# Performance work log

Hardware: AMD Instinct MI355X
Metric: run time of the kernel (lower is better)

Reference implementation:

```python
import jax, jax.numpy as jnp
from jax import lax
import numpy as np

D_MODEL = 1024
BATCH = 8
SEQ = 4096
DEPTH = 2
DEC_BATCH = 4
DEC_SEQ = 8192

HEAD_DIM = 64
N_ATTN_HEADS = 8
ATTN_WIDTH = N_ATTN_HEADS * HEAD_DIM
DILATED_PATTERNS = ((128, 1), (512, 4), (2048, 16))
ROT_DIM = HEAD_DIM // 4
ROPE_THETA = 500000.0
N_DN_HEADS = 4
DN_HEAD_DIM = 128
DN_WIDTH = N_DN_HEADS * DN_HEAD_DIM
CHUNK = 64
CONV_K = 5
D_FF = 2816
IN_WIDTH = 3 * ATTN_WIDTH + 4 * DN_WIDTH + 4 * N_DN_HEADS
MIX_WIDTH = ATTN_WIDTH + DN_WIDTH
N_MOD = 9
EPS = 1e-6


def _rmsnorm(x, w):
    xf = x.astype(jnp.float32)
    y = xf * lax.rsqrt(jnp.mean(xf * xf, axis=-1, keepdims=True) + EPS)
    return (y * w.astype(jnp.float32)).astype(x.dtype)


def _l2norm(x):
    return x * lax.rsqrt(jnp.sum(x * x, axis=-1, keepdims=True) + EPS)


def _partial_rope(x):
    S = x.shape[1]
    half = ROT_DIM // 2
    inv = ROPE_THETA ** (-jnp.arange(half, dtype=jnp.float32) / half)
    ang = jnp.arange(S, dtype=jnp.float32)[:, None] * inv[None, :]
    cos = jnp.cos(ang)[None, :, None, :]
    sin = jnp.sin(ang)[None, :, None, :]
    xr = x[..., :ROT_DIM].astype(jnp.float32)
    x1, x2 = xr[..., :half], xr[..., half:]
    rot = jnp.concatenate([x1 * cos - x2 * sin, x2 * cos + x1 * sin], axis=-1).astype(x.dtype)
    return jnp.concatenate([rot, x[..., ROT_DIM:]], axis=-1)


def _dilated_window_attn(q, k, v, dilation, radius):
    B, S, H, Dh = q.shape
    L = S // dilation
    G = B * dilation

    def to_sub(t):
        return t.reshape(B, L, dilation, H, Dh).transpose(0, 2, 1, 3, 4).reshape(G, L, H, Dh)

    qs, ks, vs = to_sub(q), to_sub(k), to_sub(v)
    nb = -(-L // radius)
    Lp = nb * radius
    qb = jnp.pad(qs, ((0, 0), (0, Lp - L), (0, 0), (0, 0))).reshape(G, nb, radius, H, Dh)

    def kblocks(t):
        tp = jnp.pad(t, ((0, 0), (radius, Lp - L + radius), (0, 0), (0, 0))).reshape(G, nb + 2, radius, H, Dh)
        return jnp.concatenate([tp[:, :-2], tp[:, 1:-1], tp[:, 2:]], axis=2)

    kb, vb = kblocks(ks), kblocks(vs)
    qpos = np.arange(nb)[:, None] * radius + np.arange(radius)[None, :]
    kpos = np.arange(nb)[:, None] * radius - radius + np.arange(3 * radius)[None, :]
    valid = ((kpos[:, None, :] >= 0) & (kpos[:, None, :] < L)
             & (np.abs(qpos[:, :, None] - kpos[:, None, :]) <= radius))

    scores = jnp.einsum('gnqhd,gnkhd->gnhqk', qb, kb).astype(jnp.float32) * (Dh ** -0.5)
    scores = jnp.where(valid[None, :, None], scores, -1e30)
    m = jnp.max(scores, axis=-1, keepdims=True)
    p = jnp.exp(scores - m)
    denom = jnp.sum(p, axis=-1, keepdims=True)
    o = jnp.einsum('gnhqk,gnkhd->gnhqd', p, vb.astype(jnp.float32)) / denom
    lse = (m + jnp.log(denom))[..., 0]

    o = o.transpose(0, 1, 3, 2, 4).reshape(G, Lp, H, Dh)[:, :L]
    o = o.reshape(B, dilation, L, H, Dh).transpose(0, 2, 1, 3, 4).reshape(B, S, H, Dh)
    lse = lse.transpose(0, 1, 3, 2).reshape(G, Lp, H)[:, :L]
    lse = lse.reshape(B, dilation, L, H).transpose(0, 2, 1, 3).reshape(B, S, H)
    return o, lse


def _short_conv(x, w):
    S = x.shape[1]
    pad = CONV_K // 2
    xp = jnp.pad(x, ((0, 0), (pad, pad), (0, 0)))
    y = xp[:, 0:S] * w[0]
    for j in range(1, CONV_K):
        y = y + xp[:, j:j + S] * w[j]
    return jax.nn.silu(y)


def _gated_delta_chunked(q, k, v, g, beta):
    B, S, H, Dk = q.shape
    Dv = v.shape[-1]
    N = S // CHUNK

    def chunks(t):
        return t.reshape(B, N, CHUNK, H, t.shape[-1]).transpose(1, 0, 3, 2, 4)

    qc, kc, vc = chunks(q), chunks(k), chunks(v)
    gc = jnp.cumsum(g.reshape(B, N, CHUNK, H).transpose(1, 0, 3, 2), axis=-1)
    bc = beta.reshape(B, N, CHUNK, H).transpose(1, 0, 3, 2)
    lower = np.tril(np.ones((CHUNK, CHUNK), dtype=bool))
    strict = np.tril(np.ones((CHUNK, CHUNK), dtype=bool), -1)
    decay = jnp.exp(jnp.where(lower, gc[..., :, None] - gc[..., None, :], -jnp.inf))
    kbeta = kc * bc[..., None]
    A = jnp.where(strict, jnp.einsum('nbhid,nbhjd->nbhij', kbeta, kc) * decay, 0.0)
    eye = jnp.eye(CHUNK, dtype=jnp.float32)
    T = lax.linalg.triangular_solve(eye + A, jnp.broadcast_to(eye, A.shape), left_side=True, lower=True)
    u = T @ (vc * bc[..., None])
    w = T @ (kbeta * jnp.exp(gc)[..., None])
    qk = jnp.einsum('nbhid,nbhjd->nbhij', qc, kc) * decay

    def step(state, xs):
        q_i, k_i, u_i, w_i, qk_i, g_i = xs
        v_new = u_i - w_i @ state
        o = (q_i * jnp.exp(g_i)[..., None]) @ state + qk_i @ v_new
        g_last = g_i[..., -1]
        k_dec = k_i * jnp.exp(g_last[..., None] - g_i)[..., None]
        state = state * jnp.exp(g_last)[..., None, None] + jnp.einsum('bhcd,bhce->bhde', k_dec, v_new)
        return state, o

    state0 = jnp.zeros((B, H, Dk, Dv), jnp.float32)
    _, o = lax.scan(step, state0, (qc, kc, u, w, qk, gc))
    return o.transpose(1, 0, 3, 2, 4).reshape(B, S, H, Dv)


def _mixer(h, w_in, conv_w, a_log, dt_bias, dn_norm, w_out):
    B, S, _ = h.shape
    proj = h @ w_in
    aq, ak, av, dn_qkv, z, a, b = jnp.split(
        proj, [ATTN_WIDTH, 2 * ATTN_WIDTH, 3 * ATTN_WIDTH, 3 * ATTN_WIDTH + 3 * DN_WIDTH,
               3 * ATTN_WIDTH + 4 * DN_WIDTH, 3 * ATTN_WIDTH + 4 * DN_WIDTH + 2 * N_DN_HEADS], axis=-1)

    aq = _partial_rope(aq.reshape(B, S, N_ATTN_HEADS, HEAD_DIM))
    ak = _partial_rope(ak.reshape(B, S, N_ATTN_HEADS, HEAD_DIM))
    av = av.reshape(B, S, N_ATTN_HEADS, HEAD_DIM)
    outs, lses = [], []
    for window, dil in DILATED_PATTERNS:
        o_g, lse_g = _dilated_window_attn(aq, ak, av, dil, window // (2 * dil))
        outs.append(o_g)
        lses.append(lse_g)
    wts = jax.nn.softmax(jnp.stack(lses, axis=0), axis=0)
    attn = jnp.sum(wts[..., None] * jnp.stack(outs, axis=0), axis=0)
    attn = attn.reshape(B, S, ATTN_WIDTH).astype(h.dtype)

    qkv = _short_conv(dn_qkv, conv_w).astype(jnp.float32)
    dq, dk, dv = jnp.split(qkv, 3, axis=-1)
    dq = _l2norm(dq.reshape(B, S, N_DN_HEADS, DN_HEAD_DIM)) * (DN_HEAD_DIM ** -0.5)
    dk = _l2norm(dk.reshape(B, S, N_DN_HEADS, DN_HEAD_DIM))
    dv = dv.reshape(B, S, N_DN_HEADS, DN_HEAD_DIM)
    a = a.astype(jnp.float32).reshape(B, S, 2, N_DN_HEADS)
    g = -jnp.exp(a_log.astype(jnp.float32)) * jax.nn.softplus(a + dt_bias.astype(jnp.float32))
    beta = jax.nn.sigmoid(b.astype(jnp.float32).reshape(B, S, 2, N_DN_HEADS))
    o_f = _gated_delta_chunked(dq, dk, dv, g[:, :, 0], beta[:, :, 0])
    flip = lambda t: jnp.flip(t, axis=1)
    o_b = flip(_gated_delta_chunked(flip(dq), flip(dk), flip(dv), flip(g[:, :, 1]), flip(beta[:, :, 1])))
    o = o_f + o_b
    zf = z.astype(jnp.float32).reshape(B, S, N_DN_HEADS, DN_HEAD_DIM)
    o = o * lax.rsqrt(jnp.mean(o * o, axis=-1, keepdims=True) + EPS) * dn_norm.astype(jnp.float32) * jax.nn.silu(zf)
    dn = o.reshape(B, S, DN_WIDTH).astype(h.dtype)

    return jnp.concatenate([attn, dn], axis=-1) @ w_out


def _swiglu(h, w_gate, w_up, w_down):
    return (jax.nn.silu(h @ w_gate) * (h @ w_up)) @ w_down


def _trunk(x, c, ada_w, ada_b, norm_ffn1, ffn1_w_gate, ffn1_w_up, ffn1_w_down, norm_mix, w_in, conv_w,
           a_log, dt_bias, dn_norm, w_out, norm_ffn2, ffn2_w_gate, ffn2_w_up, ffn2_w_down, norm_final):
    sc = jax.nn.silu(c)
    for l in range(DEPTH):
        mod = (sc @ ada_w[l] + ada_b[l])[:, None, :]
        sh1, sc1, gt1, sh2, sc2, gt2, sh3, sc3, gt3 = jnp.split(mod, N_MOD, axis=-1)
        h = _rmsnorm(x, norm_ffn1[l]) * (1 + sc1) + sh1
        x = x + 0.5 * gt1 * _swiglu(h, ffn1_w_gate[l], ffn1_w_up[l], ffn1_w_down[l])
        h = _rmsnorm(x, norm_mix[l]) * (1 + sc2) + sh2
        x = x + gt2 * _mixer(h, w_in[l], conv_w[l], a_log[l], dt_bias[l], dn_norm[l], w_out[l])
        h = _rmsnorm(x, norm_ffn2[l]) * (1 + sc3) + sh3
        x = x + 0.5 * gt3 * _swiglu(h, ffn2_w_gate[l], ffn2_w_up[l], ffn2_w_down[l])
    return _rmsnorm(x, norm_final)


def setup_inputs(seed: int = 0) -> dict:
    key = jax.random.key(seed)
    ks = jax.random.split(key, 24)
    f32 = jnp.float32
    D, F = D_MODEL, D_FF
    nrm = lambda k, shape, scale: jax.random.normal(k, shape, f32) * scale
    gain = lambda k, shape: 1.0 + 0.02 * jax.random.normal(k, shape, f32)
    dt = jnp.exp(jax.random.uniform(ks[13], (DEPTH, 2, N_DN_HEADS), f32, np.log(1e-3), np.log(1e-1)))
    return {
        "x_prompt": nrm(ks[0], (BATCH, SEQ, D), 1.0),
        "x_sample": nrm(ks[1], (DEC_BATCH, DEC_SEQ, D), 1.0),
        "c_prompt": nrm(ks[2], (BATCH, D), 1.0),
        "c_sample": nrm(ks[3], (DEC_BATCH, D), 1.0),
        "ada_w": nrm(ks[4], (DEPTH, D, N_MOD * D), D ** -0.5),
        "ada_b": nrm(ks[5], (DEPTH, N_MOD * D), 0.02),
        "norm_ffn1": gain(ks[6], (DEPTH, D)),
        "ffn1_w_gate": nrm(ks[7], (DEPTH, D, F), D ** -0.5),
        "ffn1_w_up": nrm(ks[8], (DEPTH, D, F), D ** -0.5),
        "ffn1_w_down": nrm(ks[9], (DEPTH, F, D), F ** -0.5),
        "norm_mix": gain(ks[10], (DEPTH, D)),
        "w_in": nrm(ks[11], (DEPTH, D, IN_WIDTH), D ** -0.5),
        "conv_w": nrm(ks[12], (DEPTH, CONV_K, 3 * DN_WIDTH), CONV_K ** -0.5),
        "a_log": jnp.log(jax.random.uniform(ks[14], (DEPTH, 2, N_DN_HEADS), f32, 1.0, 16.0)),
        "dt_bias": dt + jnp.log(-jnp.expm1(-dt)),
        "dn_norm": gain(ks[15], (DEPTH, DN_HEAD_DIM)),
        "w_out": nrm(ks[16], (DEPTH, MIX_WIDTH, D), MIX_WIDTH ** -0.5),
        "norm_ffn2": gain(ks[17], (DEPTH, D)),
        "ffn2_w_gate": nrm(ks[18], (DEPTH, D, F), D ** -0.5),
        "ffn2_w_up": nrm(ks[19], (DEPTH, D, F), D ** -0.5),
        "ffn2_w_down": nrm(ks[20], (DEPTH, F, D), F ** -0.5),
        "norm_final": gain(ks[21], (D,)),
    }


def reference(x_prompt, x_sample, c_prompt, c_sample, ada_w, ada_b, norm_ffn1, ffn1_w_gate, ffn1_w_up,
              ffn1_w_down, norm_mix, w_in, conv_w, a_log, dt_bias, dn_norm, w_out, norm_ffn2, ffn2_w_gate,
              ffn2_w_up, ffn2_w_down, norm_final):
    y_prompt = _trunk(x_prompt, c_prompt, ada_w, ada_b, norm_ffn1, ffn1_w_gate, ffn1_w_up, ffn1_w_down,
                      norm_mix, w_in, conv_w, a_log, dt_bias, dn_norm, w_out, norm_ffn2, ffn2_w_gate,
                      ffn2_w_up, ffn2_w_down, norm_final)
    y_sample = _trunk(x_sample, c_sample, ada_w, ada_b, norm_ffn1, ffn1_w_gate, ffn1_w_up, ffn1_w_down,
                      norm_mix, w_in, conv_w, a_log, dt_bias, dn_norm, w_out, norm_ffn2, ffn2_w_gate,
                      ffn2_w_up, ffn2_w_down, norm_final)
    return (y_prompt, y_sample)
```

## Files before the change

### kernel.hip

```cpp
#include <hip/hip_runtime.h>
#include <hip/hip_cooperative_groups.h>
#include <cstdio>
#include <cstdint>
namespace cg = cooperative_groups;
namespace pg8 {
#define PG8_LAS __attribute__((address_space(3)))
typedef unsigned short bf16_t;
typedef short bf16x8 __attribute__((ext_vector_type(8)));
typedef float f32x4 __attribute__((ext_vector_type(4)));
typedef unsigned u32x4 __attribute__((ext_vector_type(4)));
constexpr int BM = 256, BK = 64, HALF = 128, HTB = HALF * BK * 2  , STAGE_BYTES = 8 * HTB, NXCD = 8, WGM = 8;

__host__ __device__ __forceinline__ int lds_byte(int r, int c) { const int st = (r >> 4) * 2 + (c >> 5), rr = r & 15, cc = c & 31, ob = rr * 64 + cc * 2; return st * 1024 + (ob ^ (((ob >> 9) & 1) << 5)); }
__host__ __device__ __forceinline__ void stage_rc(int b, int& R, int& C) { const int st = b / 1024, sb = b % 1024, swz = sb ^ (((sb >> 9) & 1) << 5); R = (st >> 1) * 16 + swz / 64; C = (st & 1) * 32 + (swz % 64) / 2; }
__host__ __device__ __forceinline__ int perm32(int rho) { const int n = rho >> 4, i = rho & 15; return 8 * (i >> 2) + 4 * n + (i & 3); }

struct Unit { int pm, pn; };
struct Gemm { const bf16_t* A; const bf16_t* Bt; int M, N, K; };

struct StaticOrder {
    int nM, nN, nwg, G, c;
    __host__ __device__ void init(int M, int N, int G_, int c_) { nM = M / BM; nN = N / BM; nwg = nM * nN; G = G_; c = c_; }
    __host__ __device__ bool next(int i, Unit& u) const {
        const long L = (long)i * G + c; if (L >= nwg) return false;
// ... 168 lines not shown
            const bool last = (t == nt - 2);
            const char* a1 = cA + (size_t)(t + 1) * kstep;
            const char* a2 = last ? nA : cA + (size_t)(t + 2) * kstep; const char* b2 = last ? nB : cB + (size_t)(t + 2) * kstep;
            const char* a3 = a2 + kstep; const char* b3 = b2 + kstep;
            if (last && has_next) S.a_ready(nxt);
            if constexpr (SP2) {
            PG8_LDB(B0, 0, 0); PG8_LDB(B1, 0, 1); PG8_SCHED; PG8_LDA(At, 0, 0); PG8_STAGE(PG8_SA(1, 1), a1 + hstep, voffA);
            PG8_WAIT_V(8); PG8_WAIT_L(0); PG8_BAR; PG8_MMA(0, 0, At, B0); PG8_MMA(0, 1, At, B1); PG8_BAR; PG8_SCHED;
            PG8_LDA(At, 0, 1); PG8_STAGE(PG8_SB(0, 0), b2, voffB); PG8_STAGE(PG8_SB(0, 1), b2 + hstep, voffB); PG8_STAGE(PG8_SA(0, 0), a2, voffA);
            PG8_WAIT_V(8); PG8_WAIT_L(0); PG8_BAR; PG8_MMA(1, 0, At, B0); PG8_MMA(1, 1, At, B1); PG8_BAR; PG8_SCHED;
            PG8_LDB(B0, 1, 0); PG8_LDB(B1, 1, 1); PG8_SCHED; PG8_LDA(At, 1, 0); PG8_STAGE(PG8_SA(0, 1), a2 + hstep, voffA);
            PG8_WAIT_V(8); PG8_WAIT_L(0); PG8_BAR; PG8_MMA(0, 0, At, B0); PG8_MMA(0, 1, At, B1); PG8_BAR; PG8_SCHED;
            PG8_LDA(At, 1, 1); PG8_STAGE(PG8_SB(1, 0), b3, voffB); PG8_STAGE(PG8_SB(1, 1), b3 + hstep, voffB); PG8_STAGE(PG8_SA(1, 0), a3, voffA);
            PG8_WAIT_V(8); PG8_WAIT_L(0); PG8_BAR; PG8_MMA(1, 0, At, B0); PG8_MMA(1, 1, At, B1); PG8_BAR; PG8_SCHED;
            } else {
            PG8_LDB(B0, 0, 0); PG8_SCHED; PG8_LDA(At, 0, 0); PG8_STAGE(PG8_SA(1, 1), a1 + hstep, voffA);
            PG8_WAIT_L(8); PG8_BAR; PG8_WAIT_L(0); PG8_MMA(0, 0, At, B0); PG8_BAR; PG8_SCHED;
            PG8_LDB(B1, 0, 1); PG8_STAGE(PG8_SB(0, 0), b2, voffB);
            PG8_BAR; PG8_WAIT_L(0); PG8_MMA(0, 1, At, B1); PG8_BAR;
            PG8_LDA(At, 0, 1); PG8_STAGE(PG8_SA(0, 0), a2, voffA);
            PG8_BAR; PG8_WAIT_L(0); PG8_MMA(1, 0, At, B0); PG8_BAR; PG8_SCHED;
            PG8_STAGE(PG8_SB(0, 1), b2 + hstep, voffB);
            PG8_WAIT_V(6); PG8_BAR; PG8_MMA(1, 1, At, B1); PG8_BAR;
            PG8_LDB(B0, 1, 0); PG8_SCHED; PG8_LDA(At, 1, 0); PG8_STAGE(PG8_SA(0, 1), a2 + hstep, voffA);
            PG8_WAIT_L(8); PG8_BAR; PG8_WAIT_L(0); PG8_MMA(0, 0, At, B0); PG8_BAR; PG8_SCHED;
            PG8_LDB(B1, 1, 1); PG8_STAGE(PG8_SB(1, 0), b3, voffB);
            PG8_BAR; PG8_WAIT_L(0); PG8_MMA(0, 1, At, B1); PG8_BAR;
            PG8_LDA(At, 1, 1); PG8_STAGE(PG8_SA(1, 0), a3, voffA);
            PG8_BAR; PG8_WAIT_L(0); PG8_MMA(1, 0, At, B0); PG8_BAR; PG8_SCHED;
            PG8_STAGE(PG8_SB(1, 1), b3 + hstep, voffB);
            PG8_WAIT_V(6); PG8_BAR; PG8_MMA(1, 1, At, B1); PG8_BAR;
            }
        }
        if constexpr (ALIGN_EPI) { if (wr == 0) PG8_BAR; }
        if constexpr (!Epi::AFTER_DRAIN) { E(acc, cur, wr, wc, fr, fq); S.done(cur); }
        if (!has_next) break;
#pragma unroll
        for (int a = 0; a < 2; ++a)
#pragma unroll
            for (int b = 0; b < 2; ++b)
#pragma unroll
                for (int m = 0; m < 4; ++m)
#pragma unroll
                    for (int n = 0; n < 2; ++n) acc[a][b][m][n] = (f32x4){0.f, 0.f, 0.f, 0.f};
        cur = nxt; cA = nA; cB = nB; ++ui;
        if constexpr (ALIGN_EPI) { if (wr == 1) PG8_BAR; }
    }
    PG8_WAIT_V(0);
    if constexpr (!ALIGN_EPI) { if (wr == 0) PG8_BAR; }
    PG8_BAR;
    if constexpr (Epi::AFTER_DRAIN) { E.fused(acc, cur, wr, wc, fr, fq, lds, wid, lane); S.done(cur); }
#undef PG8_SA
#undef PG8_SB
#undef PG8_STAGE
#undef PG8_LDA
#undef PG8_LDB
#undef PG8_MMA
#undef PG8_WAIT_V
#undef PG8_WAIT_L
#undef PG8_BAR
#undef PG8_SCHED
}
}

#define LAS __attribute__((address_space(3)))
typedef unsigned short bf16;
typedef short bf16x8 __attribute__((ext_vector_type(8)));
typedef short s16x4 __attribute__((ext_vector_type(4)));
typedef float f32x4 __attribute__((ext_vector_type(4)));
typedef unsigned v4u __attribute__((ext_vector_type(4)));
typedef unsigned v2u __attribute__((ext_vector_type(2)));
#define MFMA16(a, b, c) __builtin_amdgcn_mfma_f32_16x16x32_bf16((a), (b), (c), 0, 0, 0)
#define CAT8(lo, hi) __builtin_shufflevector((lo), (hi), 0, 1, 2, 3, 4, 5, 6, 7)
#define LDS_WAIT() asm volatile("s_waitcnt lgkmcnt(0)" ::: "memory")

constexpr int D = 1024, FF = 2816, MH = 32768, NPROJ = 3840, INW = 3600;
constexpr float EPS = 1e-6f;
constexpr size_t MiB = 1u << 20;
constexpr size_t WS_MOD = 1 * MiB, WS_ROPE = 2 * MiB;
constexpr size_t WS_WGU1 = 4 * MiB, WS_WD1 = 15 * MiB, WS_WIN = 15 * MiB + 5632 * 1024, WS_WOUT = 28 * MiB, WS_WGU2 = 30 * MiB, WS_WD2 = 41 * MiB;
constexpr size_t WS_H = 48 * MiB, WS_DQ = 48 * MiB, WS_DK = 80 * MiB, WS_DV = 112 * MiB, WS_OF = 80 * MiB, WS_OB = 112 * MiB;
constexpr size_t WS_ACT = 112 * MiB, WS_PA = 144 * MiB, WS_Z = 240 * MiB, WS_CH = 272 * MiB, WS_PD = 272 * MiB, WS_OG = 272 * MiB, WS_LSE = 368 * MiB, WS_MIX = 374 * MiB;
constexpr size_t WS_AB = 496 * MiB, WS_GB = 498 * MiB, WS_GC = 500 * MiB, WS_END = 501 * MiB;
constexpr int LDS_BYTES = 163840;
constexpr int CHJOB = 57344;

__device__ __forceinline__ float bf2f(unsigned short v) { return __uint_as_float(((unsigned)v) << 16); }
__device__ __forceinline__ float bflo(unsigned w) { return __uint_as_float(w << 16); }
__device__ __forceinline__ float bfhi(unsigned w) { return __uint_as_float(w & 0xffff0000u); }
__device__ __forceinline__ unsigned pk2(float lo, float hi) { return pg8::cvt_pk_bf16(lo, hi); }
__device__ __forceinline__ float opaque_one() { float o = 1.0f; asm volatile("" : "+v"(o)); return o; }
__device__ __forceinline__ float silu(float v) { return v * __builtin_amdgcn_rcpf(1.0f + __expf(-v)); }
__device__ __forceinline__ float xmax16(float x) { auto r = __builtin_amdgcn_permlane16_swap(__float_as_uint(x), __float_as_uint(x), false, false); return fmaxf(__uint_as_float(r[0]), __uint_as_float(r[1])); }
__device__ __forceinline__ float xmax32(float x) { auto r = __builtin_amdgcn_permlane32_swap(__float_as_uint(x), __float_as_uint(x), false, false); return fmaxf(__uint_as_float(r[0]), __uint_as_float(r[1])); }
__device__ __forceinline__ float xsum16(float x) { auto r = __builtin_amdgcn_permlane16_swap(__float_as_uint(x), __float_as_uint(x), false, false); return __uint_as_float(r[0]) + __uint_as_float(r[1]); }
__device__ __forceinline__ float xsum32(float x) { auto r = __builtin_amdgcn_permlane32_swap(__float_as_uint(x), __float_as_uint(x), false, false); return __uint_as_float(r[0]) + __uint_as_float(r[1]); }
__device__ __forceinline__ float wave_sum(float v) {
#pragma unroll
    for (int o = 1; o < 64; o <<= 1) v += __shfl_xor(v, o);
    return v;
}
__device__ __forceinline__ bf16x8 pack8(const f32x4 a, const f32x4 b) {
    v4u w; w.x = pk2(a[0], a[1]); w.y = pk2(a[2], a[3]); w.z = pk2(b[0], b[1]); w.w = pk2(b[2], b[3]);
    return __builtin_bit_cast(bf16x8, w);
}
__device__ __forceinline__ bf16x8 pack8cv(const f32x4 a, const f32x4 b) {
    v4u w; w.x = pg8::cvt_pk_bf16_cv(a[0], a[1]); w.y = pg8::cvt_pk_bf16_cv(a[2], a[3]); w.z = pg8::cvt_pk_bf16_cv(b[0], b[1]); w.w = pg8::cvt_pk_bf16_cv(b[2], b[3]);
    return __builtin_bit_cast(bf16x8, w);
}
__device__ __forceinline__ f32x4 ld_bf4(const bf16* p) { const v2u w = *(const v2u*)p; return (f32x4){bflo(w.x), bfhi(w.x), bflo(w.y), bfhi(w.y)}; }

__device__ __forceinline__ void ph_mod(const float* c_prompt, const float* c_sample, const float* ada_w, const float* ada_b, float* MOD, LAS unsigned char* lds) {
    const int tid = pg8::otid(), lane = tid & 63, wave = tid >> 6;
    LAS float* sc = (LAS float*)lds;
    LAS float* red = (LAS float*)(lds + 49152);
    for (int i = tid; i < 12 * 1024; i += 512) { const int b = i >> 10, k = i & 1023; const float v = b < 8 ? c_prompt[b * 1024 + k] : c_sample[(b - 8) * 1024 + k]; sc[i] = silu(v); }
    __syncthreads();
    const int cl = tid & 7, kg = tid >> 3;
    for (int item = blockIdx.x; item < 576; item += gridDim.x) {
        const int layer = item / 288, cg32 = item % 288, col = cg32 * 32 + cl * 4;
        float acc[12][4];
#pragma unroll
        for (int b = 0; b < 12; ++b)
#pragma unroll
            for (int j = 0; j < 4; ++j) acc[b][j] = 0.f;
        const float* wp = ada_w + (size_t)layer * 1024 * 9216 + col;
#pragma unroll 4
        for (int kk = 0; kk < 16; ++kk) { const int k = kg * 16 + kk; const f32x4 w = *(const f32x4*)(wp + (size_t)k * 9216);
#pragma unroll
            for (int b = 0; b < 12; ++b) { const float s = sc[b * 1024 + k];
#pragma unroll
                for (int j = 0; j < 4; ++j) acc[b][j] += s * w[j]; } }
#pragma unroll
        for (int b = 0; b < 12; ++b)
#pragma unroll
            for (int j = 0; j < 4; ++j) { float v = acc[b][j]; v += __shfl_xor(v, 8); v += __shfl_xor(v, 16); v += __shfl_xor(v, 32); if ((lane >> 3) == 0) red[(wave * 8 + cl) * 48 + b * 4 + j] = v; }
        __syncthreads();
        if (tid < 384) { const int b = tid >> 5, c = tid & 31; float s = 0.f;
#pragma unroll
            for (int w = 0; w < 8; ++w) s += red[(w * 8 + (c >> 2)) * 48 + b * 4 + (c & 3)];
            MOD[(size_t)(layer * 12 + b) * 9216 + cg32 * 32 + c] = s + ada_b[layer * 9216 + cg32 * 32 + c]; }
        __syncthreads();
    }
}
__device__ __forceinline__ void ph_rope(float* ROPE) {
    for (int idx = blockIdx.x * 512 + pg8::otid(); idx < 8192 * 8; idx += gridDim.x * 512) {
        const int s = idx >> 3, i = idx & 7;
        const float inv = exp2f(-(float)i * 0.125f * 18.931568569324174f);
        const float ang = (float)s * inv;
        double rev = (double)ang * 0.15915494309189535; rev -= __builtin_rint(rev);
        const float fr = (float)rev;
        ROPE[s * 16 + i] = __builtin_amdgcn_cosf(fr); ROPE[s * 16 + 8 + i] = __builtin_amdgcn_sinf(fr);
    }
}
__device__ __forceinline__ void tr_item(const float* W, int K, int N, bf16* WT, int k0, int n0, int dst_row0, LAS float* scr, int lane) {
#pragma unroll 8
    for (int i = 0; i < 32; ++i) { const int kk = 2 * i + (lane >> 5), n = n0 + (lane & 31); scr[kk * 33 + (lane & 31)] = (n < N) ? W[(size_t)(k0 + kk) * N + n] : 0.f; }
    LDS_WAIT();
    const int c = lane & 7;
#pragma unroll
    for (int j = 0; j < 4; ++j) { const int n = (lane >> 3) + 8 * j; const LAS float* s = scr + (8 * c) * 33 + n;
        v4u o; o.x = pk2(s[0 * 33], s[1 * 33]); o.y = pk2(s[2 * 33], s[3 * 33]); o.z = pk2(s[4 * 33], s[5 * 33]); o.w = pk2(s[6 * 33], s[7 * 33]);
        *(v4u*)(WT + (size_t)(dst_row0 + n) * K + k0 + 8 * c) = o; }
    LDS_WAIT();
}
__device__ __forceinline__ void ph_wconv(const float* wg1, const float* wu1, const float* wd1, const float* wg2, const float* wu2, const float* wd2, const float* win, const float* wout,
// ... 23 lines not shown
}
__device__ __forceinline__ void ph_norm(const float* x, const float* nw, const float* modl, int sb, int half, bf16* H) {
    const int tid_ = pg8::otid(), lane = tid_ & 63, wave = tid_ >> 6;
    const int gw = blockIdx.x * 8 + wave, NGW = gridDim.x * 8;
    for (int r0 = gw * 16; r0 < MH; r0 += NGW * 16) {
        const int batch = half ? 8 + (r0 >> 13) : (r0 >> 12);
        const float* mp = modl + (size_t)batch * 9216 + sb * 3072;
        f32x4 A[4], B[4];
#pragma unroll
        for (int j = 0; j < 4; ++j) { const int c = 4 * lane + 256 * j; const f32x4 w = *(const f32x4*)(nw + c), sh = *(const f32x4*)(mp + c), scl = *(const f32x4*)(mp + 1024 + c); A[j] = w * (1.0f + scl); B[j] = sh; }
        for (int r = r0; r < r0 + 16; ++r) {
            const f32x4* xr = (const f32x4*)(x + (size_t)r * D) + lane;
            f32x4 v[4]; float s = 0.f;
#pragma unroll
            for (int j = 0; j < 4; ++j) { v[j] = xr[64 * j]; s += (v[j].x * v[j].x + v[j].y * v[j].y) + (v[j].z * v[j].z + v[j].w * v[j].w); }
            const float rstd = __builtin_amdgcn_rsqf(wave_sum(s) * (1.f / D) + EPS);
            v2u* o8 = (v2u*)(H + (size_t)r * D) + lane;
#pragma unroll
            for (int j = 0; j < 4; ++j) { const f32x4 h = v[j] * rstd * A[j] + B[j]; v2u w; w.x = pk2(h.x, h.y); w.y = pk2(h.z, h.w); o8[64 * j] = w; }
        }
    }
}
__device__ __forceinline__ void ph_final(float* x, const float* nw) {
    const int tid_ = pg8::otid(), lane = tid_ & 63, wave = tid_ >> 6;
    const int gw = blockIdx.x * 8 + wave, NGW = gridDim.x * 8;
    f32x4 A[4];
#pragma unroll
    for (int j = 0; j < 4; ++j) A[j] = *(const f32x4*)(nw + 4 * lane + 256 * j);
    for (int r = gw; r < 2 * MH; r += NGW) {
        f32x4* xr = (f32x4*)(x + (size_t)r * D) + lane;
        f32x4 v[4]; float s = 0.f;
#pragma unroll
        for (int j = 0; j < 4; ++j) { v[j] = xr[64 * j]; s += (v[j].x * v[j].x + v[j].y * v[j].y) + (v[j].z * v[j].z + v[j].w * v[j].w); }
        const float rstd = __builtin_amdgcn_rsqf(wave_sum(s) * (1.f / D) + EPS);
#pragma unroll
        for (int j = 0; j < 4; ++j) xr[64 * j] = v[j] * rstd * A[j];
    }
}
__device__ __forceinline__ void ph_dnpre(const bf16* PD, const float* AB, const float* conv_w, const float* a_log, const float* dt_bias,
                                         bf16* DQ, bf16* DK, bf16* DV, float* GB, int S) {
    const int tid_ = pg8::otid(), lane = tid_ & 63, wave = tid_ >> 6;
    const int gw = blockIdx.x * 8 + wave, NGW = gridDim.x * 8;
    for (int t0 = gw * 16; t0 < MH; t0 += NGW * 16) {
        const int s0 = t0 & (S - 1);
        for (int part = 0; part < 3; ++part) {
            const bf16* src = PD + part * 512 + lane * 8;
            bf16* dst = (part == 0 ? DQ : (part == 1 ? DK : DV)) + lane * 8;
            f32x4 w[5][2];
#pragma unroll
            for (int j = 0; j < 5; ++j) { const float* wp = conv_w + j * 1536 + part * 512 + lane * 8; w[j][0] = *(const f32x4*)wp; w[j][1] = *(const f32x4*)(wp + 4); }
            v4u r0, r1, r2, r3, r4;
            const v4u zero = {0u, 0u, 0u, 0u};
#define ROWLD(off) (((unsigned)(s0 + (off)) < (unsigned)S) ? *(const v4u*)(src + (size_t)(t0 + (off)) * 1536) : zero)
            r0 = ROWLD(-2); r1 = ROWLD(-1); r2 = ROWLD(0); r3 = ROWLD(1);
            for (int i = 0; i < 16; ++i) {
                r4 = ROWLD(i + 2);
                f32x4 y0, y1;
#define TAP(rr, j, first) { const f32x4 a = {bflo(rr.x), bfhi(rr.x), bflo(rr.y), bfhi(rr.y)}, b = {bflo(rr.z), bfhi(rr.z), bflo(rr.w), bfhi(rr.w)}; \
                    if (first) { y0 = a * w[j][0]; y1 = b * w[j][1]; } else { y0 += a * w[j][0]; y1 += b * w[j][1]; } }
                TAP(r0, 0, true) TAP(r1, 1, false) TAP(r2, 2, false) TAP(r3, 3, false) TAP(r4, 4, false)
#undef TAP
#pragma unroll
                for (int e = 0; e < 4; ++e) { y0[e] = silu(y0[e]); y1[e] = silu(y1[e]); }
                if (part < 2) {
                    float ss = (y0.x * y0.x + y0.y * y0.y) + (y0.z * y0.z + y0.w * y0.w) + (y1.x * y1.x + y1.y * y1.y) + (y1.z * y1.z + y1.w * y1.w);
                    ss += __shfl_xor(ss, 1); ss += __shfl_xor(ss, 2); ss += __shfl_xor(ss, 4); ss += __shfl_xor(ss, 8);
                    const float scl = __builtin_amdgcn_rsqf(ss + EPS) * (part == 0 ? 0.08838834764831845f : 1.0f);
                    y0 *= scl; y1 *= scl;
                }
                v4u o; o.x = pk2(y0.x, y0.y); o.y = pk2(y0.z, y0.w); o.z = pk2(y1.x, y1.y); o.w = pk2(y1.z, y1.w);
                *(v4u*)(dst + (size_t)(t0 + i) * 512) = o;
                r0 = r1; r1 = r2; r2 = r3; r3 = r4;
            }
#undef ROWLD
        }
#pragma unroll
        for (int jj = 0; jj < 4; ++jj) { const int idx = lane + 64 * jj, tok = t0 + (idx >> 4), c = idx & 15; const float v = AB[(size_t)tok * 16 + c];
            float res;
            if (c < 8) { const float xx = v + dt_bias[c]; const float sp = fmaxf(xx, 0.f) + __logf(1.0f + __expf(-fabsf(xx))); res = -__expf(a_log[c]) * sp; }
            else res = __builtin_amdgcn_rcpf(1.0f + __expf(-v));
            GB[(size_t)tok * 16 + c] = res; }
    }
}
__device__ __forceinline__ void ph_attn(const bf16* P, bf16* OG, float* LSE, int S, int lgS, LAS unsigned char* lds) {
    const int tid = pg8::otid(), lane = tid & 63, wave = tid >> 6, l15 = lane & 15, g = lane >> 4;
    const float one = opaque_one();
    LAS unsigned char* KL = lds; LAS unsigned char* VT = lds + 46080;
    v4u kvr[5], vvr[5];
#define AT_DECODE(u_) const int tb = (u_) & 255, h = ((u_) >> 8) & 7, p = (u_) >> 11; const int lgd = 2 * p, L = S >> lgd, nb = L >> 7, bps = S >> 7; \
        const int seq = tb >> (lgS - 7), lb = tb & (bps - 1); const int r = lb / nb, ib = lb - r * nb, i0 = ib << 7; const int seqbase = seq << lgS;
#define AT_LOAD(u_) do { AT_DECODE(u_) _Pragma("unroll") for (int j = 0; j < 5; ++j) { const int idx = tid + 512 * j; const int kl = idx >> 3, pc = idx & 7, ik = i0 - 64 + kl; \
            kvr[j] = (v4u){0u, 0u, 0u, 0u}; vvr[j] = kvr[j]; \
            if (idx < 288 * 8 && ik >= 0 && ik < L) { const bf16* src = P + (size_t)(seqbase + (ik << lgd) + r) * 1536 + h * 64 + pc * 8; kvr[j] = *(const v4u*)(src + 512); vvr[j] = *(const v4u*)(src + 1024); } } } while (0)
    if ((int)blockIdx.x < 3 * 8 * 256) AT_LOAD((int)blockIdx.x);
    for (int u = blockIdx.x; u < 3 * 8 * 256; u += gridDim.x) {
        AT_DECODE(u)
        __syncthreads();
#pragma unroll
        for (int j = 0; j < 5; ++j) { const int idx = tid + 512 * j; const int kl = idx >> 3, pc = idx & 7;
            const int k5 = kl & 31, klp = (kl & ~31) + ((k5 & 16) ? (8 * ((k5 - 16) >> 2) + 4 + (k5 & 3)) : (8 * (k5 >> 2) + (k5 & 3)));
            if (idx < 288 * 8) { *(LAS v4u*)(KL + kl * 160 + pc * 16) = kvr[j];
#pragma unroll
                for (int e = 0; e < 8; ++e) { const unsigned wv = vvr[j][e >> 1]; *(LAS unsigned short*)(VT + (pc * 8 + e) * 608 + klp * 2) = (unsigned short)((e & 1) ? (wv >> 16) : (wv & 0xffffu)); } } }
        if (u + (int)gridDim.x < 3 * 8 * 256) AT_LOAD(u + (int)gridDim.x);
        __syncthreads();
        const int iq = i0 + 16 * wave + l15, tokq = seqbase + (iq << lgd) + r;
        bf16x8 qf[2];
#pragma unroll
        for (int ks = 0; ks < 2; ++ks) qf[ks] = *(const bf16x8*)(P + (size_t)tokq * 1536 + h * 64 + 32 * ks + 8 * g);
        f32x4 acc[4];
#pragma unroll
        for (int dt = 0; dt < 4; ++dt) acc[dt] = (f32x4){0.f, 0.f, 0.f, 0.f};
        float m = -1e30f, lsum = 0.f;
        for (int s = 0; s < 5; ++s) {
            const int kl0 = 32 * (wave >> 1) + 32 * s;
            bf16x8 ka[2][2], vfr[4];
#pragma unroll
            for (int t = 0; t < 2; ++t)
#pragma unroll
                for (int ks = 0; ks < 2; ++ks) ka[t][ks] = *(const LAS bf16x8*)(KL + (kl0 + 16 * t + l15) * 160 + (32 * ks + 8 * g) * 2);
#pragma unroll
            for (int dt = 0; dt < 4; ++dt) vfr[dt] = *(const LAS bf16x8*)(VT + (16 * dt + l15) * 608 + kl0 * 2 + 16 * g);
            __builtin_amdgcn_sched_barrier(0);
            f32x4 c[2];
#pragma unroll
            for (int t = 0; t < 2; ++t) { c[t] = (f32x4){0.f, 0.f, 0.f, 0.f};
#pragma unroll
                for (int ks = 0; ks < 2; ++ks) c[t] = MFMA16(ka[t][ks], qf[ks], c[t]); }
            float sc[8]; float mx = -1e30f;
#pragma unroll
            for (int t = 0; t < 2; ++t)
#pragma unroll
                for (int rg = 0; rg < 4; ++rg) { const int ik = i0 - 64 + kl0 + 16 * t + 4 * g + rg, dl = ik - iq;
                    const bool valid = (ik >= 0) && (ik < L) && (dl <= 64) && (dl >= -64);
                    const float sv = valid ? c[t][rg] * 0.18033688011112042f : -1e30f; sc[t * 4 + rg] = sv; mx = fmaxf(mx, sv); }
            mx = xmax32(xmax16(mx));
            const float mn = fmaxf(m, mx), alpha = __builtin_amdgcn_exp2f(m - mn); m = mn;
            float ps = 0.f; f32x4 p0, p1;
#pragma unroll
            for (int e = 0; e < 4; ++e) { p0[e] = __builtin_amdgcn_exp2f(sc[e] - mn); p1[e] = __builtin_amdgcn_exp2f(sc[4 + e] - mn); ps += p0[e] + p1[e]; }
            lsum = lsum * alpha + ps;
            const bf16x8 pf = pack8(p0 * one, p1 * one);
#pragma unroll
            for (int dt = 0; dt < 4; ++dt) { acc[dt] *= alpha;
                acc[dt] = MFMA16(vfr[dt], pf, acc[dt]); }
        }
        lsum = xsum32(xsum16(lsum));
        const float inv = 1.0f / lsum;
        bf16* og = OG + ((size_t)p * MH + tokq) * 512 + h * 64 + 4 * g;
#pragma unroll
        for (int dt = 0; dt < 4; ++dt) { v2u w; w.x = pk2(acc[dt][0] * inv, acc[dt][1] * inv); w.y = pk2(acc[dt][2] * inv, acc[dt][3] * inv); *(v2u*)(og + 16 * dt) = w; }
        if (g == 0) LSE[((size_t)p * MH + tokq) * 8 + h] = (m + __log2f(lsum)) * 0.6931471805599453f;
    }
#undef AT_LOAD
#undef AT_DECODE
}
__device__ __forceinline__ void ph_chunk(const bf16* DQ, const bf16* DK, const bf16* DV, const float* GB, unsigned char* CH, float* GC, int S, int lgS, LAS unsigned char* lds) {
    const int tid_ = pg8::otid(), lane = tid_ & 63, wave = tid_ >> 6, l15 = lane & 15, g = lane >> 4;
    const float one = opaque_one();
    LAS unsigned char* wl = lds + wave * 18432;
    LAS float* Al = (LAS float*)wl; LAS float* gcs = (LAS float*)(wl + 17408); LAS float* bts = gcs + 64;
    LAS bf16* TP = (LAS bf16*)wl; LAS bf16* TPP = (LAS bf16*)(wl + 8192);
    for (int job = blockIdx.x * 8 + wave; job < 4096; job += gridDim.x * 8) {
        const int dir = job & 1, h = (job >> 1) & 3, cgi = job >> 3, cps = S >> 6;
        const int seq = cgi >> (lgS - 6), n = cgi & (cps - 1), seqbase = seq << lgS;
#define TOK(c) (seqbase + (dir ? (S - 1 - (64 * n + (c))) : (64 * n + (c))))
        {   const int tokc = TOK(lane);
            const float gv = GB[(size_t)tokc * 16 + dir * 4 + h], bv = GB[(size_t)tokc * 16 + 8 + dir * 4 + h];
            float cs = gv;
#pragma unroll
            for (int o = 1; o < 64; o <<= 1) { const float t = __shfl_up(cs, o); if (lane >= o) cs += t; }
            gcs[lane] = cs; bts[lane] = bv; GC[(size_t)job * 64 + lane] = cs; }
        LDS_WAIT();
        bf16x8 kf[4][4];
#pragma unroll
        for (int t = 0; t < 4; ++t)
#pragma unroll
            for (int ks = 0; ks < 4; ++ks) kf[t][ks] = *(const bf16x8*)(DK + (size_t)TOK(16 * t + l15) * 512 + h * 128 + 32 * ks + 8 * g);
#pragma unroll
        for (int it = 0; it < 4; ++it) { const int i = 16 * it + l15; const float gi = gcs[i], bi = bts[i];
#pragma unroll
            for (int jt = 0; jt <= it; ++jt) { f32x4 c = {0.f, 0.f, 0.f, 0.f};
#pragma unroll
                for (int ks = 0; ks < 4; ++ks) c = MFMA16(kf[jt][ks], kf[it][ks], c);
                const f32x4 gj = *(const LAS f32x4*)(gcs + 16 * jt + 4 * g); f32x4 o;
#pragma unroll
                for (int rg = 0; rg < 4; ++rg) { const int j = 16 * jt + 4 * g + rg; o[rg] = (j < i) ? bi * c[rg] * __expf(gi - gj[rg]) : 0.f; }
                *(LAS f32x4*)(Al + i * 68 + 16 * jt + 4 * g) = o; } }
        unsigned char* chb = CH + (size_t)job * CHJOB;
        bf16* UT = (bf16*)chb; bf16* Wm = (bf16*)(chb + 16384); bf16* KT = (bf16*)(chb + 32768); bf16* QK = (bf16*)(chb + 49152);
#pragma unroll
        for (int it = 0; it < 4; ++it) { const int i = 16 * it + l15; const float gi = gcs[i];
            bf16x8 qfr[4];
#pragma unroll
            for (int ks = 0; ks < 4; ++ks) qfr[ks] = *(const bf16x8*)(DQ + (size_t)TOK(i) * 512 + h * 128 + 32 * ks + 8 * g);
#pragma unroll
            for (int jt = 0; jt < 4; ++jt) { v2u out = {0u, 0u};
                if (jt <= it) { f32x4 c = {0.f, 0.f, 0.f, 0.f};
#pragma unroll
                    for (int ks = 0; ks < 4; ++ks) c = MFMA16(kf[jt][ks], qfr[ks], c);
                    const f32x4 gj = *(const LAS f32x4*)(gcs + 16 * jt + 4 * g); f32x4 o;
#pragma unroll
                    for (int rg = 0; rg < 4; ++rg) { const int j = 16 * jt + 4 * g + rg; o[rg] = (j <= i) ? c[rg] * __expf(gi - gj[rg]) : 0.f; }
                    out.x = pk2(o[0], o[1]); out.y = pk2(o[2], o[3]); }
                *(v2u*)(QK + i * 64 + 16 * jt + 4 * g) = out; } }
        LDS_WAIT();
        float t[64];
#pragma unroll
        for (int i = 0; i < 64; ++i) { float a0 = 0.f, a1 = 0.f, a2 = 0.f, a3 = 0.f;
#pragma unroll
            for (int j4 = 0; j4 * 4 < i; ++j4) { const f32x4 a = *(const LAS f32x4*)(Al + i * 68 + 4 * j4);
                if (4 * j4 + 0 < i) a0 += a[0] * t[4 * j4 + 0];
                if (4 * j4 + 1 < i) a1 += a[1] * t[4 * j4 + 1];
                if (4 * j4 + 2 < i) a2 += a[2] * t[4 * j4 + 2];
                if (4 * j4 + 3 < i) a3 += a[3] * t[4 * j4 + 3]; }
            t[i] = ((lane == i) ? 1.f : 0.f) - ((a0 + a1) + (a2 + a3)); }
        const float bc = bts[lane], ec = bc * __expf(gcs[lane]);
        LDS_WAIT();
#pragma unroll
        for (int i = 0; i < 64; ++i) { const unsigned w = pk2(t[i] * bc, t[i] * ec); TP[i * 64 + lane] = (bf16)(w & 0xffffu); TPP[i * 64 + lane] = (bf16)(w >> 16); }
        LDS_WAIT();
        bf16x8 tf[4][2];
#pragma unroll
        for (int mt = 0; mt < 4; ++mt)
#pragma unroll
            for (int ks = 0; ks < 2; ++ks) tf[mt][ks] = *(const LAS bf16x8*)(TP + (16 * mt + l15) * 64 + 32 * ks + 8 * g);
        for (int nt = 0; nt < 8; ++nt) {
            bf16x8 vf[2];
#pragma unroll
            for (int ks = 0; ks < 2; ++ks)
#pragma unroll
                for (int e = 0; e < 8; ++e) vf[ks][e] = (short)DV[(size_t)TOK(32 * ks + 8 * g + e) * 512 + h * 128 + 16 * nt + l15];
#pragma unroll
            for (int mt = 0; mt < 4; ++mt) { f32x4 c = {0.f, 0.f, 0.f, 0.f};
#pragma unroll
// ... 182 lines not shown
            v4u o;
#pragma unroll
            for (int e = 0; e < 4; ++e) { const float n0 = (e < 2) ? nw0[2 * e] : nw1[2 * e - 4], n1 = (e < 2) ? nw0[2 * e + 1] : nw1[2 * e - 3];
                o[e] = pk2(ov[2 * e] * rs * n0 * silu(bflo(z[e])), ov[2 * e + 1] * rs * n1 * silu(bfhi(z[e]))); }
            *(v4u*)(MIX + (size_t)t * 1024 + 512 + lane * 8) = o; }
    }
}
#define XB_TMO      128
#define XB_XCNT(j)  (256  + 64 * (j))
#define XB_XSUB(j)  (1280 + 64 * (j))
#define XB_XGEN(j)  (2304 + 64 * (j))
#define XB_TOP      3328
#define XB_TOPGEN   3392
#define XCD_BAR_WORDS 3456
#define XB_SPIN_CAP (1u << 18)

__device__ __forceinline__ unsigned xb_ld(unsigned* p)              { return __hip_atomic_load(p, __ATOMIC_RELAXED, __HIP_MEMORY_SCOPE_AGENT); }
__device__ __forceinline__ unsigned xb_add(unsigned* p, unsigned v) { return __hip_atomic_fetch_add(p, v, __ATOMIC_RELAXED, __HIP_MEMORY_SCOPE_AGENT); }
__device__ __forceinline__ unsigned xb_xcc_id() { return (unsigned)__builtin_amdgcn_s_getreg((3 << 11) | 20) & 0xFu; }
#define XB_SPIN(cond, bar) do { unsigned _sp = 0; while (cond) { __builtin_amdgcn_s_sleep(1); \
    if ((++_sp & 255u) == 0u) { if (xb_ld(&(bar)[XB_TMO])) break; if (_sp > XB_SPIN_CAP) { atomicAdd(&(bar)[XB_TMO], 1u); break; } } } } while (0)

struct XcdBarrier {
    unsigned* bar; unsigned x;
    volatile LAS unsigned* st;
};

__device__ __forceinline__ XcdBarrier xcd_barrier_post(unsigned* bar, volatile LAS unsigned* st) {
    XcdBarrier b; b.bar = bar; b.x = xb_xcc_id(); b.st = st;
    if (threadIdx.x == 0) (void)xb_add(&bar[XB_XCNT(b.x)], 1u);
    return b;
}
__device__ __forceinline__ void xcd_barrier_complete(unsigned* bar, unsigned x, unsigned& nloc, unsigned& nx) {
    const unsigned G = gridDim.x * gridDim.y * gridDim.z;
    unsigned sum, cnt, mine, sp = 0u;
    for (;;) {
        sum = 0u; cnt = 0u; mine = 0u;
#pragma unroll
        for (unsigned j = 0; j < 16; ++j) { const unsigned c = xb_ld(&bar[XB_XCNT(j)]); sum += c; cnt += (c > 0u) ? 1u : 0u; mine = (j == x) ? c : mine; }
        if (sum == G) break;
        __builtin_amdgcn_s_sleep(1);
        if ((++sp & 255u) == 0u) { if (xb_ld(&bar[XB_TMO])) break; if (sp > XB_SPIN_CAP) { atomicAdd(&bar[XB_TMO], 1u); break; } }
    }
    nloc = mine > 0u ? mine : 1u; nx = cnt > 0u ? cnt : 1u;
}

__device__ __forceinline__ void xcd_barrier(const XcdBarrier& b) {
    asm volatile("s_waitcnt vmcnt(0)" ::: "memory");
    __syncthreads();
    if (threadIdx.x == 0) {
        unsigned* bar = b.bar;
        __builtin_amdgcn_s_waitcnt(0);
        unsigned nloc = b.st[0], nx = b.st[1];
        if (nloc == 0u) { xcd_barrier_complete(bar, b.x, nloc, nx); b.st[0] = nloc; b.st[1] = nx; }
        const unsigned old = xb_add(&bar[XB_XSUB(b.x)], 1u);
        const unsigned gen = old / nloc;
        if (old + 1u == (gen + 1u) * nloc) {
            __builtin_amdgcn_fence(__ATOMIC_RELEASE, "agent");
            asm volatile("s_waitcnt vmcnt(0)" ::: "memory");
            const unsigned og = xb_add(&bar[XB_TOP], 1u);
            const unsigned tg = og / nx;
            if (og + 1u == (tg + 1u) * nx) xb_add(&bar[XB_TOPGEN], 1u);
            else XB_SPIN(xb_ld(&bar[XB_TOPGEN]) == tg, bar);
            __builtin_amdgcn_fence(__ATOMIC_ACQUIRE, "agent");
            xb_add(&bar[XB_XGEN(b.x)], 1u);
            asm volatile("s_waitcnt vmcnt(0)" ::: "memory");
        } else {
            XB_SPIN(xb_ld(&bar[XB_XGEN(b.x)]) == gen, bar);
            __builtin_amdgcn_fence(__ATOMIC_ACQUIRE, "agent");
            asm volatile("s_waitcnt vmcnt(0)" ::: "memory");
        }
    }
    __syncthreads();
}

#ifndef DBG_SKIP_MIXER
#define DBG_SKIP_MIXER 0
#endif
#ifndef MK_MULTI
#define MK_MULTI 0
#endif
constexpr int NPH = 1 + 2 * (2 * 14) + 1 + 1;
static_assert(pg8::EpiProj::OFF_PA == WS_PA && pg8::EpiProj::OFF_PD == WS_PD && pg8::EpiProj::OFF_Z == WS_Z, "EpiProj offsets");
struct Args { const float* in[22]; float* out; unsigned char* ws; int lo, hi; };

__global__ void __launch_bounds__(512, 2) fwd(Args a) {
    extern __shared__ __attribute__((aligned(16))) unsigned char lds_raw[];
    LAS unsigned char* lds = (LAS unsigned char*)lds_raw;
    cg::grid_group grid = cg::this_grid();
    unsigned char* ws = a.ws;
    const int lo = a.lo, hi = a.hi; int pc = 0;
    const float* x_prompt = a.in[0]; const float* x_sample = a.in[1];
    float* MOD = (float*)(ws + WS_MOD); float* ROPE = (float*)(ws + WS_ROPE);
    bf16* H = (bf16*)(ws + WS_H); bf16* ACT = (bf16*)(ws + WS_ACT); bf16* PA = (bf16*)(ws + WS_PA); bf16* PD = (bf16*)(ws + WS_PD); bf16* Zb = (bf16*)(ws + WS_Z);
    bf16* DQ = (bf16*)(ws + WS_DQ); bf16* DK = (bf16*)(ws + WS_DK); bf16* DV = (bf16*)(ws + WS_DV); bf16* OF = (bf16*)(ws + WS_OF); bf16* OB = (bf16*)(ws + WS_OB);
    unsigned char* CH = ws + WS_CH; bf16* OG = (bf16*)(ws + WS_OG); float* LSE = (float*)(ws + WS_LSE); bf16* MIX = (bf16*)(ws + WS_MIX);
    float* AB = (float*)(ws + WS_AB); float* GB = (float*)(ws + WS_GB); float* GC = (float*)(ws + WS_GC);
#define PH_BEGIN if (pc >= lo && pc < hi) {
    { volatile LAS unsigned* st = (volatile LAS unsigned*)(lds + LDS_BYTES - 256); if (pg8::otid() < 2) st[pg8::otid()] = 0u; }
    __syncthreads();
    XcdBarrier bar = xcd_barrier_post((unsigned*)ws, (volatile LAS unsigned*)(lds + LDS_BYTES - 256));
#define PH_END } ++pc; if (pc > lo && pc < hi) { if (pc == 1) grid.sync(); else xcd_barrier(bar); }

    PH_BEGIN
        ph_mod(a.in[2], a.in[3], a.in[4], a.in[5], MOD, lds);
        ph_rope(ROPE);
        ph_wconv(a.in[7], a.in[8], a.in[9], a.in[18], a.in[19], a.in[20], a.in[11], a.in[16], 0, ws, lds);
    PH_END
    for (int layer = 0; layer < 2; ++layer) {
        if (layer == 1) {
            PH_BEGIN ph_wconv(a.in[7], a.in[8], a.in[9], a.in[18], a.in[19], a.in[20], a.in[11], a.in[16], 1, ws, lds); PH_END
        }
        const float* modl = MOD + (size_t)layer * 12 * 9216;
        for (int half = 0; half < 2; ++half) {
            const int S = half ? 8192 : 4096, lgS = half ? 13 : 12;
            float* X = a.out + (size_t)half * MH * D;
            const float* xin0 = half ? x_sample : x_prompt;
            for (int sb = 0; sb < 3; ++sb) {
                if (DBG_SKIP_MIXER && sb == 1) continue;
                const bool first = (layer == 0 && sb == 0);
                const float* xsrc = first ? xin0 : X;
                const float* nw = (sb == 0 ? a.in[6] : (sb == 1 ? a.in[10] : a.in[17])) + layer * D;
                PH_BEGIN ph_norm(xsrc, nw, modl, sb, half, H); PH_END
                if (sb != 1) {
                    PH_BEGIN
                        pg8::Gemm g{H, (const bf16*)(ws + (sb ? WS_WGU2 : WS_WGU1)), MH, 2 * FF, D}; pg8::StaticOrder So; So.init(MH, 2 * FF, gridDim.x, (int)blockIdx.x);
                        pg8::EpiSwiGLU E{ACT, FF};
                        pg8::gemm_phase<pg8::EpiSwiGLU, pg8::StaticOrder, true, true>(lds, g, So, E);
                    PH_END
                    PH_BEGIN
                        pg8::Gemm g{ACT, (const bf16*)(ws + (sb ? WS_WD2 : WS_WD1)), MH, D, FF}; pg8::StaticOrder So; So.init(MH, D, gridDim.x, (int)blockIdx.x);
                        pg8::EpiResid E{xsrc, X, modl + (3 * sb + 2) * 1024, 0.5f, half};
                        pg8::gemm_phase<pg8::EpiResid, pg8::StaticOrder, true, true>(lds, g, So, E);
                    PH_END
                } else {
                    PH_BEGIN
                        pg8::Gemm g{H, (const bf16*)(ws + WS_WIN), MH, NPROJ, D}; pg8::StaticOrder So; So.init(MH, NPROJ, gridDim.x, (int)blockIdx.x);
                        pg8::EpiProj E{ws, AB, ROPE, S - 1};
                        pg8::gemm_phase<pg8::EpiProj, pg8::StaticOrder, true, true>(lds, g, So, E);
                    PH_END
                    PH_BEGIN ph_dnpre(PD, AB, a.in[12] + (size_t)layer * 5 * 1536, a.in[13] + layer * 8, a.in[14] + layer * 8, DQ, DK, DV, GB, S); PH_END
                    PH_BEGIN ph_chunk(DQ, DK, DV, GB, CH, GC, S, lgS, lds); PH_END
                    PH_BEGIN ph_scan(DQ, CH, GC, OF, OB, S, lgS, half, lds); PH_END
                    PH_BEGIN ph_attn(PA, OG, LSE, S, lgS, lds); PH_END
                    PH_BEGIN ph_post(OG, LSE, OF, OB, Zb, a.in[15] + layer * 128, MIX); PH_END
                    PH_BEGIN
                        pg8::Gemm g{MIX, (const bf16*)(ws + WS_WOUT), MH, D, D}; pg8::StaticOrder So; So.init(MH, D, gridDim.x, (int)blockIdx.x);
                        pg8::EpiResid E{X, X, modl + 5 * 1024, 1.0f, half};
                        pg8::gemm_phase<pg8::EpiResid, pg8::StaticOrder, true, true>(lds, g, So, E);
                    PH_END
                }
            }
        }
    }
    PH_BEGIN ph_final(a.out, a.in[21]); PH_END
}

extern "C" void kernel_launch(void* const* d_in, const int* in_sizes, int n_in, void* d_out, int out_size, void* d_ws, size_t ws_size, hipStream_t stream) {
    static int grid = 0;
    if (grid == 0) {
        if (n_in != 22 || ws_size < WS_END) { fprintf(stderr, "kernel_launch: unexpected n_in %d / ws_size %zu\n", n_in, ws_size); grid = -1; return; }
        int dev = 0, cus = 0, per_cu = 0;
        hipGetDevice(&dev); hipDeviceGetAttribute(&cus, hipDeviceAttributeMultiprocessorCount, dev);
        if (hipFuncSetAttribute((const void*)fwd, hipFuncAttributeMaxDynamicSharedMemorySize, LDS_BYTES) != hipSuccess) { fprintf(stderr, "kernel_launch: hipFuncSetAttribute failed\n"); grid = -1; return; }
        if (hipOccupancyMaxActiveBlocksPerMultiprocessor(&per_cu, (const void*)fwd, 512, LDS_BYTES) != hipSuccess || per_cu < 1) { per_cu = 1; (void)hipGetLastError(); }
        grid = cus * per_cu;
        fprintf(stderr, "kernel_launch: grid %d (cus %d x %d), ws %zu MiB\n", grid, cus, per_cu, ws_size >> 20);
    }
    if (grid < 0) return;
    if (hipMemsetAsync(d_ws, 0, 16384, stream) != hipSuccess) { fprintf(stderr, "kernel_launch: memset failed\n"); return; }
    Args a{};
    for (int i = 0; i < 22; ++i) a.in[i] = (const float*)d_in[i];
    a.out = (float*)d_out; a.ws = (unsigned char*)d_ws;
#if MK_MULTI
    for (int p = 0; p < NPH; ++p) { a.lo = p; a.hi = p + 1; hipLaunchKernelGGL(fwd, dim3(grid), dim3(512), LDS_BYTES, stream, a); }
#else
    a.lo = 0; a.hi = NPH;
    void* args[] = {&a};
    hipError_t e = hipLaunchCooperativeKernel((const void*)fwd, dim3(grid), dim3(512), args, LDS_BYTES, stream);
    if (e != hipSuccess) fprintf(stderr, "cooperative launch failed: %s (grid %d)\n", hipGetErrorString(e), grid);
#endif
}
```

Measured before the change: 9.050 ms.

## Overlap DeltaNet scan with attention via separate buffers and dynamic work stealing

When the workspace is large enough, attention output and LSE go to separate buffers. This lets the barrier between the DeltaNet scan phase and the attention phase be dropped, so the two phases can run concurrently. Attention work units are then handed out through a global atomic counter, so blocks that finish the scan early pick up attention tiles. The next unit is prefetched after the ticket is read. This needs a larger workspace and adds atomics and an extra LDS broadcast per unit, and it only takes effect if ws_size is at least the new end offset.

```diff
diff --git a/kernel.hip b/kernel.hip
--- a/kernel.hip
+++ b/kernel.hip
@@ -274,6 +274,8 @@
 constexpr size_t WS_H = 48 * MiB, WS_DQ = 48 * MiB, WS_DK = 80 * MiB, WS_DV = 112 * MiB, WS_OF = 80 * MiB, WS_OB = 112 * MiB;
 constexpr size_t WS_ACT = 112 * MiB, WS_PA = 144 * MiB, WS_Z = 240 * MiB, WS_CH = 272 * MiB, WS_PD = 272 * MiB, WS_OG = 272 * MiB, WS_LSE = 368 * MiB, WS_MIX = 374 * MiB;
 constexpr size_t WS_AB = 496 * MiB, WS_GB = 498 * MiB, WS_GC = 500 * MiB, WS_END = 501 * MiB;
+constexpr size_t WS_OG2 = 512 * MiB, WS_LSE2 = 608 * MiB, WS_OVL_END = 612 * MiB;
+constexpr int ACTR_WORD = 3600;
 constexpr int LDS_BYTES = 163840;
 constexpr int CHJOB = 57344;
 
@@ -463,7 +465,7 @@
             GB[(size_t)tok * 16 + c] = res; }
     }
 }
-__device__ __forceinline__ void ph_attn(const bf16* P, bf16* OG, float* LSE, int S, int lgS, LAS unsigned char* lds) {
+__device__ __forceinline__ void ph_attn(const bf16* P, bf16* OG, float* LSE, int S, int lgS, LAS unsigned char* lds, unsigned* ctr) {
     const int tid = pg8::otid(), lane = tid & 63, wave = tid >> 6, l15 = lane & 15, g = lane >> 4;
     const float one = opaque_one();
     LAS unsigned char* KL = lds; LAS unsigned char* VT = lds + 46080;
@@ -473,8 +475,13 @@
 #define AT_LOAD(u_) do { AT_DECODE(u_) _Pragma("unroll") for (int j = 0; j < 5; ++j) { const int idx = tid + 512 * j; const int kl = idx >> 3, pc = idx & 7, ik = i0 - 64 + kl; \
             kvr[j] = (v4u){0u, 0u, 0u, 0u}; vvr[j] = kvr[j]; \
             if (idx < 288 * 8 && ik >= 0 && ik < L) { const bf16* src = P + (size_t)(seqbase + (ik << lgd) + r) * 1536 + h * 64 + pc * 8; kvr[j] = *(const v4u*)(src + 512); vvr[j] = *(const v4u*)(src + 1024); } } } while (0)
-    if ((int)blockIdx.x < 3 * 8 * 256) AT_LOAD((int)blockIdx.x);
-    for (int u = blockIdx.x; u < 3 * 8 * 256; u += gridDim.x) {
+    constexpr int NU = 3 * 8 * 256;
+    volatile LAS unsigned* uw = (volatile LAS unsigned*)(lds + LDS_BYTES - 192);
+    unsigned tk = 0u; int u, un;
+    if (ctr) { if (tid == 0) uw[0] = atomicAdd(ctr, 1u); __syncthreads(); u = __builtin_amdgcn_readfirstlane((int)uw[0]); if (tid == 0) tk = atomicAdd(ctr, 1u); }
+    else u = (int)blockIdx.x;
+    if (u < NU) AT_LOAD(u);
+    while (u < NU) {
         AT_DECODE(u)
         __syncthreads();
 #pragma unroll
@@ -483,8 +490,10 @@
             if (idx < 288 * 8) { *(LAS v4u*)(KL + kl * 160 + pc * 16) = kvr[j];
 #pragma unroll
                 for (int e = 0; e < 8; ++e) { const unsigned wv = vvr[j][e >> 1]; *(LAS unsigned short*)(VT + (pc * 8 + e) * 608 + klp * 2) = (unsigned short)((e & 1) ? (wv >> 16) : (wv & 0xffffu)); } } }
-        if (u + (int)gridDim.x < 3 * 8 * 256) AT_LOAD(u + (int)gridDim.x);
+        if (ctr && tid == 0) uw[0] = tk;
         __syncthreads();
+        if (ctr) { un = __builtin_amdgcn_readfirstlane((int)uw[0]); if (tid == 0) tk = atomicAdd(ctr, 1u); } else un = u + (int)gridDim.x;
+        if (un < NU) AT_LOAD(un);
         const int iq = i0 + 16 * wave + l15, tokq = seqbase + (iq << lgd) + r;
         bf16x8 qf[2];
 #pragma unroll
@@ -532,6 +541,7 @@
 #pragma unroll
         for (int dt = 0; dt < 4; ++dt) { v2u w; w.x = pk2(acc[dt][0] * inv, acc[dt][1] * inv); w.y = pk2(acc[dt][2] * inv, acc[dt][3] * inv); *(v2u*)(og + 16 * dt) = w; }
         if (g == 0) LSE[((size_t)p * MH + tokq) * 8 + h] = (m + __log2f(lsum)) * 0.6931471805599453f;
+        u = un;
     }
 #undef AT_LOAD
 #undef AT_DECODE
@@ -880,7 +890,7 @@
 #endif
 constexpr int NPH = 1 + 2 * (2 * 14) + 1 + 1;
 static_assert(pg8::EpiProj::OFF_PA == WS_PA && pg8::EpiProj::OFF_PD == WS_PD && pg8::EpiProj::OFF_Z == WS_Z, "EpiProj offsets");
-struct Args { const float* in[22]; float* out; unsigned char* ws; int lo, hi; };
+struct Args { const float* in[22]; float* out; unsigned char* ws; int lo, hi; int big, pad; };
 
 __global__ void __launch_bounds__(512, 2) fwd(Args a) {
     extern __shared__ __attribute__((aligned(16))) unsigned char lds_raw[];
@@ -888,6 +898,8 @@
     cg::grid_group grid = cg::this_grid();
     unsigned char* ws = a.ws;
     const int lo = a.lo, hi = a.hi; int pc = 0;
+    const bool big = a.big != 0;
+    bf16* OGp = (bf16*)(ws + (big ? WS_OG2 : WS_OG)); float* LSEp = (float*)(ws + (big ? WS_LSE2 : WS_LSE));
     const float* x_prompt = a.in[0]; const float* x_sample = a.in[1];
     float* MOD = (float*)(ws + WS_MOD); float* ROPE = (float*)(ws + WS_ROPE);
     bf16* H = (bf16*)(ws + WS_H); bf16* ACT = (bf16*)(ws + WS_ACT); bf16* PA = (bf16*)(ws + WS_PA); bf16* PD = (bf16*)(ws + WS_PD); bf16* Zb = (bf16*)(ws + WS_Z);
@@ -899,6 +911,7 @@
     __syncthreads();
     XcdBarrier bar = xcd_barrier_post((unsigned*)ws, (volatile LAS unsigned*)(lds + LDS_BYTES - 256));
 #define PH_END } ++pc; if (pc > lo && pc < hi) { if (pc == 1) grid.sync(); else xcd_barrier(bar); }
+#define PH_END_IF(c_) } ++pc; if ((c_) && pc > lo && pc < hi) { xcd_barrier(bar); }
 
     PH_BEGIN
         ph_mod(a.in[2], a.in[3], a.in[4], a.in[5], MOD, lds);
@@ -939,9 +952,9 @@
                     PH_END
                     PH_BEGIN ph_dnpre(PD, AB, a.in[12] + (size_t)layer * 5 * 1536, a.in[13] + layer * 8, a.in[14] + layer * 8, DQ, DK, DV, GB, S); PH_END
                     PH_BEGIN ph_chunk(DQ, DK, DV, GB, CH, GC, S, lgS, lds); PH_END
-                    PH_BEGIN ph_scan(DQ, CH, GC, OF, OB, S, lgS, half, lds); PH_END
-                    PH_BEGIN ph_attn(PA, OG, LSE, S, lgS, lds); PH_END
-                    PH_BEGIN ph_post(OG, LSE, OF, OB, Zb, a.in[15] + layer * 128, MIX); PH_END
+                    PH_BEGIN ph_scan(DQ, CH, GC, OF, OB, S, lgS, half, lds); PH_END_IF(!big)
+                    PH_BEGIN ph_attn(PA, OGp, LSEp, S, lgS, lds, big ? (unsigned*)ws + ACTR_WORD + 16 * (layer * 2 + half) : (unsigned*)nullptr); PH_END
+                    PH_BEGIN ph_post(OGp, LSEp, OF, OB, Zb, a.in[15] + layer * 128, MIX); PH_END
                     PH_BEGIN
                         pg8::Gemm g{MIX, (const bf16*)(ws + WS_WOUT), MH, D, D}; pg8::StaticOrder So; So.init(MH, D, gridDim.x, (int)blockIdx.x);
                         pg8::EpiResid E{X, X, modl + 5 * 1024, 1.0f, half};
@@ -969,7 +982,7 @@
     if (hipMemsetAsync(d_ws, 0, 16384, stream) != hipSuccess) { fprintf(stderr, "kernel_launch: memset failed\n"); return; }
     Args a{};
     for (int i = 0; i < 22; ++i) a.in[i] = (const float*)d_in[i];
-    a.out = (float*)d_out; a.ws = (unsigned char*)d_ws;
+    a.out = (float*)d_out; a.ws = (unsigned char*)d_ws; a.big = (ws_size >= WS_OVL_END) ? 1 : 0;
 #if MK_MULTI
     for (int p = 0; p < NPH; ++p) { a.lo = p; a.hi = p + 1; hipLaunchKernelGGL(fwd, dim3(grid), dim3(512), LDS_BYTES, stream, a); }
 #else
```

New measurement: 8.685 ms. 4.0% less time.
